# Performance work log

Hardware: AMD Instinct MI355X
Metric: run time of the kernel (lower is better)

Reference implementation:

```python
"""Two-layer hybrid streaming-encoder trunk with parallel head groups per layer.

Each layer: pre-RMSNorm -> ONE combined input projection whose columns are split
into a chunked-band relative-bias attention group (8 heads x 64, QK-norm) and a
chunked gMLP spatial-gating group (8 channel groups x 64) -> per-group output
RMSNorm -> concatenation -> ONE output projection -> residual; then pre-RMSNorm
SwiGLU FFN -> residual. All mixing is chunk-causal with CHUNK = 64 frames.

Inputs:  x (BATCH, SEQ, D_MODEL) float32 plus per-layer parameters stacked on a
         leading DEPTH axis.
Output:  (BATCH, SEQ, D_MODEL)
"""
import jax, jax.numpy as jnp
from jax import lax

D_MODEL = 1024
BATCH = 8
SEQ = 2048
DEPTH = 2

CHUNK = 64
MIX_WIDTH = D_MODEL
ATT_HEADS = 8
HEAD_DIM = 64
ATT_WIDTH = ATT_HEADS * HEAD_DIM
LEFT_CHUNKS = 8
BAND = (LEFT_CHUNKS + 1) * CHUNK
MAX_REL = 2 * CHUNK
GMLP_WIDTH = MIX_WIDTH - ATT_WIDTH
GMLP_GROUPS = 8
GMLP_GROUP_DIM = GMLP_WIDTH // GMLP_GROUPS
GMLP_BLOCK = 128
D_FF = ((8 * D_MODEL // 3 + 255) // 256) * 256
IN_WIDTH = 3 * ATT_WIDTH + 2 * GMLP_WIDTH
EPS = 1e-6
NEG_INF = -1e30


def rmsnorm(x, g):
    x32 = x.astype(jnp.float32)
    y = x32 * lax.rsqrt(jnp.mean(x32 * x32, axis=-1, keepdims=True) + EPS)
    return (y * g.astype(jnp.float32)).astype(x.dtype)


def band_attention(q, k, v, q_g, k_g, rel_table):
    """Chunked attention: each chunk of CHUNK queries attends to its own chunk and
    the LEFT_CHUNKS previous chunks. q,k,v: (B, S, ATT_WIDTH). rel_table: (H, 2*MAX_REL+1)."""
    B, S, _ = q.shape
    nc = S // CHUNK
    shp = (B, nc, CHUNK, ATT_HEADS, HEAD_DIM)
    q = rmsnorm(q.reshape(shp), q_g)
    k = rmsnorm(k.reshape(shp), k_g)
    v = v.reshape(shp)
    pad = ((0, 0), (LEFT_CHUNKS, 0), (0, 0), (0, 0), (0, 0))
    kp = jnp.pad(k, pad)
    vp = jnp.pad(v, pad)
    k_band = jnp.concatenate([kp[:, j:j + nc] for j in range(LEFT_CHUNKS + 1)], axis=2)
    v_band = jnp.concatenate([vp[:, j:j + nc] for j in range(LEFT_CHUNKS + 1)], axis=2)
    scores = jnp.einsum('bnqhd,bnkhd->bhnqk', q, k_band).astype(jnp.float32) * (HEAD_DIM ** -0.5)
    q_pos = LEFT_CHUNKS * CHUNK + jnp.arange(CHUNK)[:, None]
    k_pos = jnp.arange(BAND)[None, :]
    rel_idx = jnp.clip(q_pos - k_pos, -MAX_REL, MAX_REL) + MAX_REL
    bias = rel_table[:, rel_idx].astype(jnp.float32)
    scores = scores + bias[None, :, None, :, :]
    key_chunk = jnp.arange(nc)[:, None] - LEFT_CHUNKS + (jnp.arange(BAND) // CHUNK)[None, :]
    valid = key_chunk >= 0
    scores = jnp.where(valid[None, None, :, None, :], scores, NEG_INF)
    p = jax.nn.softmax(scores, axis=-1).astype(v.dtype)
    out = jnp.einsum('bhnqk,bnkhd->bnqhd', p, v_band)
    return out.reshape(B, S, ATT_WIDTH)


def spatial_gating(u, vg, norm_g, w_s, b_s):
    """gMLP spatial gating unit over blocks of GMLP_BLOCK positions, per channel group.
    u, vg: (B, S, GMLP_WIDTH); w_s: (G, T, T); b_s: (G, T)."""
    B, S, _ = u.shape
    nb = S // GMLP_BLOCK
    u = jax.nn.gelu(u)
    vg = rmsnorm(jax.nn.gelu(vg), norm_g)
    vg = vg.reshape(B, nb, GMLP_BLOCK, GMLP_GROUPS, GMLP_GROUP_DIM)
    t = jnp.arange(GMLP_BLOCK)
    mask = (t[:, None] // CHUNK) >= (t[None, :] // CHUNK)
    w = jnp.where(mask[None], w_s, jnp.zeros_like(w_s))
    mixed = jnp.einsum('gts,bnsgc->bntgc', w, vg) + b_s.T[None, None, :, :, None]
    return u * mixed.reshape(B, S, GMLP_WIDTH)


def setup_inputs(seed: int = 0) -> dict:
    key = jax.random.key(seed)
    ks = jax.random.split(key, 16)
    f32 = jnp.float32
    nrm = lambda k, shp, s: jax.random.normal(k, shp, f32) * s
    return {
        "x": nrm(ks[0], (BATCH, SEQ, D_MODEL), 1.0),
        "mix_norm_g": 1.0 + nrm(ks[1], (DEPTH, D_MODEL), 0.02),
        "w_in": nrm(ks[2], (DEPTH, D_MODEL, IN_WIDTH), D_MODEL ** -0.5),
        "q_norm_g": 1.0 + nrm(ks[3], (DEPTH, HEAD_DIM), 0.02),
        "k_norm_g": 1.0 + nrm(ks[4], (DEPTH, HEAD_DIM), 0.02),
        "rel_bias": nrm(ks[5], (DEPTH, ATT_HEADS, 2 * MAX_REL + 1), 0.1),
        "sgu_norm_g": 1.0 + nrm(ks[6], (DEPTH, GMLP_WIDTH), 0.02),
        "w_spatial": nrm(ks[7], (DEPTH, GMLP_GROUPS, GMLP_BLOCK, GMLP_BLOCK), 0.5 * GMLP_BLOCK ** -0.5),
        "b_spatial": 1.0 + nrm(ks[8], (DEPTH, GMLP_GROUPS, GMLP_BLOCK), 0.01),
        "att_out_norm_g": 1.0 + nrm(ks[9], (DEPTH, ATT_WIDTH), 0.02),
        "gmlp_out_norm_g": 1.0 + nrm(ks[10], (DEPTH, GMLP_WIDTH), 0.02),
        "w_out": nrm(ks[11], (DEPTH, MIX_WIDTH, D_MODEL), MIX_WIDTH ** -0.5),
        "ffn_norm_g": 1.0 + nrm(ks[12], (DEPTH, D_MODEL), 0.02),
        "w_ffn_in": nrm(ks[13], (DEPTH, D_MODEL, 2 * D_FF), D_MODEL ** -0.5),
        "w_ffn_out": nrm(ks[14], (DEPTH, D_FF, D_MODEL), D_FF ** -0.5),
    }


def reference(x, mix_norm_g, w_in, q_norm_g, k_norm_g, rel_bias, sgu_norm_g, w_spatial,
              b_spatial, att_out_norm_g, gmlp_out_norm_g, w_out, ffn_norm_g, w_ffn_in,
              w_ffn_out):
    split_pts = [ATT_WIDTH, 2 * ATT_WIDTH, 3 * ATT_WIDTH, 3 * ATT_WIDTH + GMLP_WIDTH]
    for l in range(DEPTH):
        h = rmsnorm(x, mix_norm_g[l])
        proj = jnp.einsum('bsd,de->bse', h, w_in[l])
        q, k, v, u, vg = jnp.split(proj, split_pts, axis=-1)
        a = band_attention(q, k, v, q_norm_g[l], k_norm_g[l], rel_bias[l])
        g = spatial_gating(u, vg, sgu_norm_g[l], w_spatial[l], b_spatial[l])
        mix = jnp.concatenate([rmsnorm(a, att_out_norm_g[l]),
                               rmsnorm(g, gmlp_out_norm_g[l])], axis=-1)
        x = x + jnp.einsum('bse,ed->bsd', mix, w_out[l])
        h = rmsnorm(x, ffn_norm_g[l])
        gate, up = jnp.split(jnp.einsum('bsd,df->bsf', h, w_ffn_in[l]), 2, axis=-1)
        x = x + jnp.einsum('bsf,fd->bsd', jax.nn.silu(gate) * up, w_ffn_out[l])
    return x
```

## Files before the change

kernel.hip:

```cpp
#include <hip/hip_runtime.h>
#include <hip/hip_cooperative_groups.h>
#include <cstdio>
#include <cstdint>
namespace cg = cooperative_groups;
namespace pg8 {
#define PG8_LAS __attribute__((address_space(3)))
typedef unsigned short bf16_t;
typedef short bf16x8 __attribute__((ext_vector_type(8)));
typedef float f32x4 __attribute__((ext_vector_type(4)));
typedef unsigned u32x4 __attribute__((ext_vector_type(4)));
constexpr int BM = 256, BK = 64, HALF = 128, HTB = HALF * BK * 2  , STAGE_BYTES = 8 * HTB, NXCD = 8, WGM = 8;

__host__ __device__ __forceinline__ int lds_byte(int r, int c) { const int st = (r >> 4) * 2 + (c >> 5), rr = r & 15, cc = c & 31, ob = rr * 64 + cc * 2; return st * 1024 + (ob ^ (((ob >> 9) & 1) << 5)); }
__host__ __device__ __forceinline__ void stage_rc(int b, int& R, int& C) { const int st = b / 1024, sb = b % 1024, swz = sb ^ (((sb >> 9) & 1) << 5); R = (st >> 1) * 16 + swz / 64; C = (st & 1) * 32 + (swz % 64) / 2; }
__host__ __device__ __forceinline__ int perm32(int rho) { const int n = rho >> 4, i = rho & 15; return 8 * (i >> 2) + 4 * n + (i & 3); }

struct Unit { int pm, pn; };
struct Gemm { const bf16_t* A; const bf16_t* Bt; int M, N, K; };

struct StaticOrder {
    int nM, nN, nwg, G, c;
    __host__ __device__ void init(int M, int N, int G_, int c_) { nM = M / BM; nN = N / BM; nwg = nM * nN; G = G_; c = c_; }
    __host__ __device__ bool next(int i, Unit& u) const {
        const long L = (long)i * G + c; if (L >= nwg) return false;
        int wgid = (int)L; { const int q = nwg / NXCD, r = nwg % NXCD, xcd = wgid % NXCD, off = wgid / NXCD; wgid = (xcd < r ? xcd * (q + 1) : r * (q + 1) + (xcd - r) * q) + off; }
        const int nig = WGM * nN, gid = wgid / nig, fm = gid * WGM, gsz = (nM - fm) < WGM ? (nM - fm) : WGM;
        u.pm = fm + ((wgid % nig) % gsz); u.pn = (wgid % nig) / gsz; return true;
    }
    __device__ __forceinline__ void a_ready(const Unit&) const {}
    __device__ __forceinline__ void done(const Unit&) const {}
};

__device__ __forceinline__ unsigned cvt_pk_bf16(float lo, float hi) { unsigned r; asm volatile("v_cvt_pk_bf16_f32 %0, %1, %2" : "=v"(r) : "v"(lo), "v"(hi)); return r; }
typedef float f32x2 __attribute__((ext_vector_type(2)));
constexpr float RMS_EPS = 1e-6f;
constexpr float LOG2E = 1.4426950408889634f;
constexpr float QSCALE = 0.125f * 1.4426950408889634f;
__device__ __forceinline__ float gelu_tanh(float x) {
    const float z2 = x * (1.5957691216057308f + 0.07135481627260025f * x * x);
    const float e = __builtin_amdgcn_exp2f(-LOG2E * z2);
    return x * __builtin_amdgcn_rcpf(1.0f + e);
}
__device__ __forceinline__ float row_rs(const float* rowss, int row) {
    const f32x4* pr = (const f32x4*)(rowss + (size_t)row * 16);
    const f32x4 a = pr[0], b = pr[1], c = pr[2], d = pr[3];
    const float ss = ((a[0] + a[1]) + (a[2] + a[3])) + ((b[0] + b[1]) + (b[2] + b[3])) + ((c[0] + c[1]) + (c[2] + c[3])) + ((d[0] + d[1]) + (d[2] + d[3]));
    return __builtin_amdgcn_rsqf(ss * (1.0f / 1024.0f) + RMS_EPS);
}
struct EpiInProj {
    static constexpr bool PERM = true, AFTER_DRAIN = false;
    bf16_t* P; const float* rowss; float* vgss; const float* qg; const float* kg;
    __device__ __forceinline__ void operator()(const f32x4 (&acc)[2][2][4][2], const Unit& u, int wr, int wc, int fr, int fq) const {
        const int region = u.pn >> 1, half = u.pn & 1;
        const int lcol = region * 512 + half * 256 + wc * 64 + fq * 8;
        float gq[2][8];
#pragma unroll
        for (int bj = 0; bj < 2; ++bj)
#pragma unroll
            for (int e = 0; e < 8; ++e) gq[bj][e] = 1.f;
        if (region < 2) { const float* g = region == 0 ? qg : kg; const float sc = region == 0 ? QSCALE : 1.f;
#pragma unroll
            for (int bj = 0; bj < 2; ++bj)
#pragma unroll
                for (int e = 0; e < 8; ++e) gq[bj][e] = g[bj * 32 + fq * 8 + e] * sc; }
#pragma unroll
        for (int ai = 0; ai < 2; ++ai)
#pragma unroll
            for (int m = 0; m < 4; ++m) {
                const int row = u.pm * BM + ai * HALF + wr * 64 + m * 16 + fr;
                const float s = row_rs(rowss, row);
                float v[2][8];
#pragma unroll
                for (int bj = 0; bj < 2; ++bj)
#pragma unroll
                    for (int n = 0; n < 2; ++n)
#pragma unroll
                        for (int i = 0; i < 4; ++i) v[bj][4 * n + i] = acc[ai][bj][m][n][i] * s;
                if (region < 2) {
                    float q = 0.f;
#pragma unroll
                    for (int bj = 0; bj < 2; ++bj)
#pragma unroll
                        for (int e = 0; e < 8; ++e) q += v[bj][e] * v[bj][e];
                    q += __shfl_xor(q, 16); q += __shfl_xor(q, 32);
                    const float r = __builtin_amdgcn_rsqf(q * (1.0f / 64.0f) + RMS_EPS);
#pragma unroll
                    for (int bj = 0; bj < 2; ++bj)
#pragma unroll
                        for (int e = 0; e < 8; ++e) v[bj][e] = v[bj][e] * r * gq[bj][e];
                } else if (region >= 3) {
#pragma unroll
                    for (int bj = 0; bj < 2; ++bj)
#pragma unroll
                        for (int e = 0; e < 8; ++e) v[bj][e] = gelu_tanh(v[bj][e]);
                    if (region == 4) {
                        float q = 0.f;
#pragma unroll
                        for (int bj = 0; bj < 2; ++bj)
#pragma unroll
                            for (int e = 0; e < 8; ++e) q += v[bj][e] * v[bj][e];
                        q += __shfl_xor(q, 16); q += __shfl_xor(q, 32);
                        if (fq == 0) vgss[(size_t)row * 8 + half * 4 + wc] = q;
                    }
                }
                bf16_t* rowp = P + (size_t)row * 2560 + lcol;
#pragma unroll
                for (int bj = 0; bj < 2; ++bj) { u32x4 w; w.x = cvt_pk_bf16(v[bj][0], v[bj][1]); w.y = cvt_pk_bf16(v[bj][2], v[bj][3]); w.z = cvt_pk_bf16(v[bj][4], v[bj][5]); w.w = cvt_pk_bf16(v[bj][6], v[bj][7]);
                    *(u32x4*)(rowp + bj * 32) = w; }
            }
    }
};
struct EpiResid {
    static constexpr bool PERM = true, AFTER_DRAIN = false;
    const float* base; float* out; bf16_t* xb; float* rowss;
    __device__ __forceinline__ void operator()(const f32x4 (&acc)[2][2][4][2], const Unit& u, int wr, int wc, int fr, int fq) const {
        const int col0 = u.pn * BM + wc * 32 + 8 * fq;
#pragma unroll
        for (int ai = 0; ai < 2; ++ai)
#pragma unroll
            for (int m = 0; m < 4; ++m) {
                const int row = u.pm * BM + ai * HALF + wr * 64 + m * 16 + fr;
                const size_t off = (size_t)row * 1024 + col0;
                float q = 0.f;
#pragma unroll
                for (int bj = 0; bj < 2; ++bj) {
                    const f32x4 b0 = *(const f32x4*)(base + off + bj * HALF), b1 = *(const f32x4*)(base + off + bj * HALF + 4);
                    const f32x4 v0 = acc[ai][bj][m][0] + b0, v1 = acc[ai][bj][m][1] + b1;
                    *(f32x4*)(out + off + bj * HALF) = v0; *(f32x4*)(out + off + bj * HALF + 4) = v1;
                    u32x4 w; w.x = cvt_pk_bf16(v0[0], v0[1]); w.y = cvt_pk_bf16(v0[2], v0[3]); w.z = cvt_pk_bf16(v1[0], v1[1]); w.w = cvt_pk_bf16(v1[2], v1[3]);
                    *(u32x4*)(xb + off + bj * HALF) = w;
                    q += (v0[0] * v0[0] + v0[1] * v0[1]) + (v0[2] * v0[2] + v0[3] * v0[3]) + (v1[0] * v1[0] + v1[1] * v1[1]) + (v1[2] * v1[2] + v1[3] * v1[3]);
                }
                q += __shfl_xor(q, 16); q += __shfl_xor(q, 32);
                if (fq == 0) rowss[(size_t)row * 16 + u.pn * 4 + wc] = q;
            }
    }
};
struct EpiSwiGLU {
    static constexpr bool PERM = true, AFTER_DRAIN = false;
    bf16_t* H; const float* rowss;
    __device__ __forceinline__ void operator()(const f32x4 (&acc)[2][2][4][2], const Unit& u, int wr, int wc, int fr, int fq) const {
        const int col0 = u.pn * 128 + wc * 32 + 8 * fq;
#pragma unroll
        for (int ai = 0; ai < 2; ++ai)
#pragma unroll
            for (int m = 0; m < 4; ++m) {
                const int row = u.pm * BM + ai * HALF + wr * 64 + m * 16 + fr;
                const float s = row_rs(rowss, row);
                float h[8];
#pragma unroll
                for (int n = 0; n < 2; ++n)
#pragma unroll
                    for (int i = 0; i < 4; ++i) { const float g = acc[ai][0][m][n][i] * s, up = acc[ai][1][m][n][i] * s;
                        h[4 * n + i] = g * __builtin_amdgcn_rcpf(1.0f + __builtin_amdgcn_exp2f(-LOG2E * g)) * up; }
                u32x4 w; w.x = cvt_pk_bf16(h[0], h[1]); w.y = cvt_pk_bf16(h[2], h[3]); w.z = cvt_pk_bf16(h[4], h[5]); w.w = cvt_pk_bf16(h[6], h[7]);
                *(u32x4*)(H + (size_t)row * 2816 + col0) = w;
            }
    }
};
template <class Epi, class Sched, bool ALIGN_EPI = false, bool SP2 = false>
__device__ __forceinline__ void gemm_phase(PG8_LAS unsigned char* lds, const Gemm g, const Sched& S, const Epi& E) {
    int tid_l = threadIdx.x; asm volatile("" : "+v"(tid_l));
    const int tid = tid_l, wid = __builtin_amdgcn_readfirstlane(tid >> 6), lane = tid & 63, wr = wid >> 2, wc = wid & 3, fr = lane & 15, fq = lane >> 4;
    const int K = g.K, nt = K / BK;
    unsigned voffA[2], voffB[2];
#pragma unroll
    for (int i = 0; i < 2; ++i) { int R, C; stage_rc(tid * 16 + i * 8192, R, C); const int Rb = Epi::PERM ? ((R & ~31) + perm32(R & 31)) : R;
        voffA[i] = (unsigned)(R * K + C) * 2u; voffB[i] = (unsigned)(Rb * K + C) * 2u; }
    const size_t kstep = (size_t)(BK * 2);
    const size_t hstep = (size_t)HALF * K * 2;
    const size_t tstep = 2 * hstep;
    const unsigned ldsw = (unsigned)wid * 1024u;
    const int aoff = lds_byte(wr * 64 + fr, fq * 8), boff = lds_byte(wc * 32 + fr, fq * 8);
#define PG8_SA(b, h) (((b) * 2 + (h)) * HTB)
#define PG8_SB(b, h) ((4 + (b) * 2 + (h)) * HTB)
#define PG8_STAGE(bufoff, gbase, voff) do { _Pragma("unroll") for (int _i = 0; _i < 2; ++_i) \
        __builtin_amdgcn_global_load_lds((const unsigned*)((const char*)(gbase) + (voff)[_i]), (PG8_LAS unsigned*)(lds + (bufoff) + ldsw + _i * 8192), 16, 0, 0); } while (0)
#define PG8_LDA(dst, b, h) do { _Pragma("unroll") for (int m = 0; m < 4; ++m) _Pragma("unroll") for (int k = 0; k < 2; ++k) dst[m][k] = *(const PG8_LAS bf16x8*)(lds + PG8_SA(b, h) + aoff + m * 2048 + k * 1024); } while (0)
#define PG8_LDB(dst, b, h) do { _Pragma("unroll") for (int n = 0; n < 2; ++n) _Pragma("unroll") for (int k = 0; k < 2; ++k) dst[n][k] = *(const PG8_LAS bf16x8*)(lds + PG8_SB(b, h) + boff + n * 2048 + k * 1024); } while (0)
#define PG8_MMA(ai, bj, At, Bt) do { __builtin_amdgcn_s_setprio(1); _Pragma("unroll") for (int m = 0; m < 4; ++m) _Pragma("unroll") for (int n = 0; n < 2; ++n) _Pragma("unroll") for (int k = 0; k < 2; ++k) \
        acc[ai][bj][m][n] = __builtin_amdgcn_mfma_f32_16x16x32_bf16(Bt[n][k], At[m][k], acc[ai][bj][m][n], 0, 0, 0); __builtin_amdgcn_s_setprio(0); } while (0)
#define PG8_WAIT_V(n) asm volatile("s_waitcnt vmcnt(" #n ")" ::: "memory")
#define PG8_WAIT_L(n) asm volatile("s_waitcnt lgkmcnt(" #n ")" ::: "memory")
#define PG8_BAR __builtin_amdgcn_s_barrier()
#define PG8_SCHED __builtin_amdgcn_sched_barrier(0)
    Unit cur, nxt; int ui = 0;
    if (!S.next(0, cur)) return;
    f32x4 acc[2][2][4][2];
#pragma unroll
    for (int a = 0; a < 2; ++a)
#pragma unroll
        for (int b = 0; b < 2; ++b)
#pragma unroll
            for (int m = 0; m < 4; ++m)
#pragma unroll
                for (int n = 0; n < 2; ++n) acc[a][b][m][n] = (f32x4){0.f, 0.f, 0.f, 0.f};
    bf16x8 At[4][2], B0[2][2], B1[2][2];
    const char* cA = (const char*)g.A + (size_t)cur.pm * tstep; const char* cB = (const char*)g.Bt + (size_t)cur.pn * tstep;
    S.a_ready(cur);
    if constexpr (SP2) {
        PG8_STAGE(PG8_SB(0, 0), cB, voffB); PG8_STAGE(PG8_SB(0, 1), cB + hstep, voffB); PG8_STAGE(PG8_SA(0, 0), cA, voffA); PG8_STAGE(PG8_SA(0, 1), cA + hstep, voffA);
        if (wr == 1) PG8_BAR;
        PG8_WAIT_V(2); PG8_BAR;
        PG8_STAGE(PG8_SB(1, 0), cB + kstep, voffB); PG8_STAGE(PG8_SA(1, 0), cA + kstep, voffA); PG8_STAGE(PG8_SB(1, 1), cB + hstep + kstep, voffB);
        PG8_WAIT_V(6); PG8_BAR;
    } else {
        PG8_STAGE(PG8_SB(0, 0), cB, voffB); PG8_STAGE(PG8_SA(0, 0), cA, voffA); PG8_STAGE(PG8_SB(0, 1), cB + hstep, voffB); PG8_STAGE(PG8_SA(0, 1), cA + hstep, voffA);
        if (wr == 1) PG8_BAR;
        PG8_WAIT_V(4); PG8_BAR;
        PG8_STAGE(PG8_SB(1, 0), cB + kstep, voffB); PG8_STAGE(PG8_SA(1, 0), cA + kstep, voffA); PG8_STAGE(PG8_SB(1, 1), cB + hstep + kstep, voffB);
        PG8_WAIT_V(6); PG8_BAR;
    }
    for (;;) {
        const bool has_next = S.next(ui + 1, nxt);
        const char* nA = has_next ? (const char*)g.A + (size_t)nxt.pm * tstep : cA; const char* nB = has_next ? (const char*)g.Bt + (size_t)nxt.pn * tstep : cB;
        for (int t = 0; t < nt; t += 2) {
            const bool last = (t == nt - 2);
            const char* a1 = cA + (size_t)(t + 1) * kstep;
            const char* a2 = last ? nA : cA + (size_t)(t + 2) * kstep; const char* b2 = last ? nB : cB + (size_t)(t + 2) * kstep;
            const char* a3 = a2 + kstep; const char* b3 = b2 + kstep;
            if (last && has_next) S.a_ready(nxt);
            if constexpr (SP2) {
            PG8_LDB(B0, 0, 0); PG8_LDB(B1, 0, 1); PG8_SCHED; PG8_LDA(At, 0, 0); PG8_STAGE(PG8_SA(1, 1), a1 + hstep, voffA);
            PG8_WAIT_V(8); PG8_WAIT_L(0); PG8_BAR; PG8_MMA(0, 0, At, B0); PG8_MMA(0, 1, At, B1); PG8_BAR; PG8_SCHED;
            PG8_LDA(At, 0, 1); PG8_STAGE(PG8_SB(0, 0), b2, voffB); PG8_STAGE(PG8_SB(0, 1), b2 + hstep, voffB); PG8_STAGE(PG8_SA(0, 0), a2, voffA);
            PG8_WAIT_V(8); PG8_WAIT_L(0); PG8_BAR; PG8_MMA(1, 0, At, B0); PG8_MMA(1, 1, At, B1); PG8_BAR; PG8_SCHED;
            PG8_LDB(B0, 1, 0); PG8_LDB(B1, 1, 1); PG8_SCHED; PG8_LDA(At, 1, 0); PG8_STAGE(PG8_SA(0, 1), a2 + hstep, voffA);
            PG8_WAIT_V(8); PG8_WAIT_L(0); PG8_BAR; PG8_MMA(0, 0, At, B0); PG8_MMA(0, 1, At, B1); PG8_BAR; PG8_SCHED;
            PG8_LDA(At, 1, 1); PG8_STAGE(PG8_SB(1, 0), b3, voffB); PG8_STAGE(PG8_SB(1, 1), b3 + hstep, voffB); PG8_STAGE(PG8_SA(1, 0), a3, voffA);
            PG8_WAIT_V(8); PG8_WAIT_L(0); PG8_BAR; PG8_MMA(1, 0, At, B0); PG8_MMA(1, 1, At, B1); PG8_BAR; PG8_SCHED;
            } else {
            PG8_LDB(B0, 0, 0); PG8_SCHED; PG8_LDA(At, 0, 0); PG8_STAGE(PG8_SA(1, 1), a1 + hstep, voffA);
            PG8_WAIT_L(8); PG8_BAR; PG8_WAIT_L(0); PG8_MMA(0, 0, At, B0); PG8_BAR; PG8_SCHED;
            PG8_LDB(B1, 0, 1); PG8_STAGE(PG8_SB(0, 0), b2, voffB);
            PG8_BAR; PG8_WAIT_L(0); PG8_MMA(0, 1, At, B1); PG8_BAR;
            PG8_LDA(At, 0, 1); PG8_STAGE(PG8_SA(0, 0), a2, voffA);
            PG8_BAR; PG8_WAIT_L(0); PG8_MMA(1, 0, At, B0); PG8_BAR; PG8_SCHED;
            PG8_STAGE(PG8_SB(0, 1), b2 + hstep, voffB);
            PG8_WAIT_V(6); PG8_BAR; PG8_MMA(1, 1, At, B1); PG8_BAR;
            PG8_LDB(B0, 1, 0); PG8_SCHED; PG8_LDA(At, 1, 0); PG8_STAGE(PG8_SA(0, 1), a2 + hstep, voffA);
            PG8_WAIT_L(8); PG8_BAR; PG8_WAIT_L(0); PG8_MMA(0, 0, At, B0); PG8_BAR; PG8_SCHED;
            PG8_LDB(B1, 1, 1); PG8_STAGE(PG8_SB(1, 0), b3, voffB);
            PG8_BAR; PG8_WAIT_L(0); PG8_MMA(0, 1, At, B1); PG8_BAR;
            PG8_LDA(At, 1, 1); PG8_STAGE(PG8_SA(1, 0), a3, voffA);
            PG8_BAR; PG8_WAIT_L(0); PG8_MMA(1, 0, At, B0); PG8_BAR; PG8_SCHED;
            PG8_STAGE(PG8_SB(1, 1), b3 + hstep, voffB);
            PG8_WAIT_V(6); PG8_BAR; PG8_MMA(1, 1, At, B1); PG8_BAR;
            }
        }
        if constexpr (ALIGN_EPI) { if (wr == 0) PG8_BAR; }
        if constexpr (!Epi::AFTER_DRAIN) { E(acc, cur, wr, wc, fr, fq); S.done(cur); }
        if (!has_next) break;
#pragma unroll
        for (int a = 0; a < 2; ++a)
#pragma unroll
            for (int b = 0; b < 2; ++b)
#pragma unroll
                for (int m = 0; m < 4; ++m)
#pragma unroll
                    for (int n = 0; n < 2; ++n) acc[a][b][m][n] = (f32x4){0.f, 0.f, 0.f, 0.f};
        cur = nxt; cA = nA; cB = nB; ++ui;
        if constexpr (ALIGN_EPI) { if (wr == 1) PG8_BAR; }
    }
    PG8_WAIT_V(0);
    if constexpr (!ALIGN_EPI) { if (wr == 0) PG8_BAR; }
    PG8_BAR;
    if constexpr (Epi::AFTER_DRAIN) { E.fused(acc, cur, wr, wc, fr, fq, lds, wid, lane); S.done(cur); }
#undef PG8_SA
#undef PG8_SB
#undef PG8_STAGE
#undef PG8_LDA
#undef PG8_LDB
#undef PG8_MMA
#undef PG8_WAIT_V
#undef PG8_WAIT_L
#undef PG8_BAR
#undef PG8_SCHED
}
}
constexpr int NB = 8, SEQ = 2048, DM = 1024, M = NB * SEQ, NIN = 2560, DFF = 2816, NFF2 = 2 * DFF, DEPTH = 2;
constexpr int NWAVES = 8;
constexpr size_t MiB = 1u << 20;
constexpr size_t WS_ROWSS = 1 * MiB;
constexpr size_t WS_VGSS = 2 * MiB;
constexpr size_t WS_WSP = 3 * MiB;
constexpr size_t WS_W0 = 4 * MiB, WS_WSTRIDE = 24 * MiB;
constexpr size_t WOFF_IN = 0, WOFF_OUT = 5 * MiB, WOFF_FIN = 7 * MiB, WOFF_FOUT = 18 * MiB;
constexpr size_t WS_XB = 52 * MiB;
constexpr size_t WS_PROJ = 84 * MiB;
constexpr size_t WS_MIX = 164 * MiB;
constexpr size_t WS_HID = 84 * MiB;
constexpr size_t WS_END = 196 * MiB;
constexpr int LDS_BYTES = 147456;

#define GAS __attribute__((address_space(1)))
#define LAS __attribute__((address_space(3)))
typedef unsigned short bf16;
typedef unsigned v4u __attribute__((ext_vector_type(4)));
typedef float f32x4 __attribute__((ext_vector_type(4)));
__device__ __forceinline__ unsigned f2bf(float f) { unsigned u = __builtin_bit_cast(unsigned, f); return (u + 0x7fffu + ((u >> 16) & 1u)) >> 16; }
__device__ __forceinline__ unsigned pk2(float lo, float hi) { return f2bf(lo) | (f2bf(hi) << 16); }
__device__ __forceinline__ float bf2f(bf16 v) { return __builtin_bit_cast(float, (unsigned)v << 16); }
__device__ __forceinline__ float wave_sum(float v) {
#pragma unroll
    for (int o = 1; o < 64; o <<= 1) v += __shfl_xor(v, o);
    return v;
}
#define LDS_WAIT() asm volatile("s_waitcnt lgkmcnt(0)" ::: "memory")

typedef short tp_s16x4 __attribute__((ext_vector_type(4)));
__device__ __forceinline__ void p0_transpose_item(const float* W, int K, int N, bf16* WT, int k0, int n0, int prow0, int prow1, const float* gk, LAS unsigned char* scr, int lane) {
    const int lr = lane >> 4, n4 = (lane & 15) * 4;
    f32x4 v[16];
#pragma unroll
    for (int i = 0; i < 16; ++i) v[i] = *(const f32x4*)(W + (size_t)(k0 + 4 * i + lr) * N + n0 + n4);
#pragma unroll
    for (int i = 0; i < 16; ++i) { const int k = 4 * i + lr; const float gg = gk ? gk[k0 + k] : 1.f;
        unsigned long long w = (unsigned long long)pk2(v[i].x * gg, v[i].y * gg) | ((unsigned long long)pk2(v[i].z * gg, v[i].w * gg) << 32);
        *(LAS unsigned long long*)(scr + k * 128 + ((n4 * 2) ^ (((k >> 1) & 1) << 6))) = w; }
    asm volatile("" ::: "memory");
    const int hh = lane >> 5, g2 = (lane >> 4) & 1, i16 = lane & 15, qq = i16 >> 2, p4 = i16 & 3;
#pragma unroll
    for (int j = 0; j < 8; ++j) { const int c = 2 * (j >> 1) + hh, nb = 32 * (j & 1) + 16 * g2;
        const int a0 = (8 * c + qq) * 128 + (((nb + 4 * p4) * 2) ^ ((qq >> 1) << 6));
        const tp_s16x4 lo = __builtin_bit_cast(tp_s16x4, __builtin_amdgcn_ds_read_tr16_b64_v4i16((LAS tp_s16x4*)(scr + a0)));
        const tp_s16x4 hi4 = __builtin_bit_cast(tp_s16x4, __builtin_amdgcn_ds_read_tr16_b64_v4i16((LAS tp_s16x4*)(scr + a0 + 4 * 128)));
        typedef short s16x8_t __attribute__((ext_vector_type(8)));
        const s16x8_t o = (s16x8_t){lo[0], lo[1], lo[2], lo[3], hi4[0], hi4[1], hi4[2], hi4[3]};
        const int prow = ((j & 1) ? prow1 : prow0) + 16 * g2 + i16;
        *(s16x8_t*)(WT + (size_t)prow * K + k0 + 8 * c) = o; }
    LDS_WAIT(); asm volatile("" ::: "memory");
}
__host__ __device__ __forceinline__ int map_in(int n) { const int T = n >> 8, nn = n & 255; return 256 * T + 128 * ((nn >> 5) & 1) + 32 * (nn >> 6) + (nn & 31); }
__host__ __device__ __forceinline__ int map_fin(int n) { return n < DFF ? 256 * (n >> 7) + (n & 127) : 256 * ((n - DFF) >> 7) + 128 + ((n - DFF) & 127); }

typedef GAS unsigned gu32;
#define RLX_AGENT __ATOMIC_RELAXED, __HIP_MEMORY_SCOPE_AGENT
constexpr int MISC_OFF = LDS_BYTES - 64;
constexpr size_t WS_BAR = 0;
constexpr size_t BAR_ZERO_BYTES = 16384;
#define XB_TMO      128
#define XB_XCNT(j)  (256  + 64 * (j))
#define XB_XSUB(j)  (1280 + 64 * (j))
// ... 16 lines not shown

__device__ __forceinline__ XcdBarrier xcd_barrier_post(unsigned* bar, volatile LAS unsigned* st) {
    XcdBarrier b; b.bar = bar; b.x = xb_xcc_id(); b.st = st;
    if (threadIdx.x == 0) (void)xb_add(&bar[XB_XCNT(b.x)], 1u);
    return b;
}
__device__ __forceinline__ void xcd_barrier_complete(unsigned* bar, unsigned x, unsigned& nloc, unsigned& nx) {
    const unsigned G = gridDim.x * gridDim.y * gridDim.z;
    unsigned sum, cnt, mine, sp = 0u;
    for (;;) {
        sum = 0u; cnt = 0u; mine = 0u;
#pragma unroll
        for (unsigned j = 0; j < 16; ++j) { const unsigned c = xb_ld(&bar[XB_XCNT(j)]); sum += c; cnt += (c > 0u) ? 1u : 0u; mine = (j == x) ? c : mine; }
        if (sum == G) break;
        __builtin_amdgcn_s_sleep(1);
        if ((++sp & 255u) == 0u) { if (xb_ld(&bar[XB_TMO])) break; if (sp > XB_SPIN_CAP) { atomicAdd(&bar[XB_TMO], 1u); break; } }
    }
    nloc = mine > 0u ? mine : 1u; nx = cnt > 0u ? cnt : 1u;
}

__device__ __forceinline__ void xcd_barrier(const XcdBarrier& b) {
    asm volatile("s_waitcnt vmcnt(0)" ::: "memory");
    __syncthreads();
    if (threadIdx.x == 0) {
        unsigned* bar = b.bar;
        __builtin_amdgcn_s_waitcnt(0);
        unsigned nloc = b.st[0], nx = b.st[1];
        if (nloc == 0u) { xcd_barrier_complete(bar, b.x, nloc, nx); b.st[0] = nloc; b.st[1] = nx; }
        const unsigned old = xb_add(&bar[XB_XSUB(b.x)], 1u);
        const unsigned gen = old / nloc;
        if (old + 1u == (gen + 1u) * nloc) {
            __builtin_amdgcn_fence(__ATOMIC_RELEASE, "agent");
            asm volatile("s_waitcnt vmcnt(0)" ::: "memory");
            const unsigned og = xb_add(&bar[XB_TOP], 1u);
            const unsigned tg = og / nx;
            if (og + 1u == (tg + 1u) * nx) xb_add(&bar[XB_TOPGEN], 1u);
            else XB_SPIN(xb_ld(&bar[XB_TOPGEN]) == tg, bar);
            __builtin_amdgcn_fence(__ATOMIC_ACQUIRE, "agent");
            xb_add(&bar[XB_XGEN(b.x)], 1u);
            asm volatile("s_waitcnt vmcnt(0)" ::: "memory");
        } else {
            XB_SPIN(xb_ld(&bar[XB_XGEN(b.x)]) == gen, bar);
            __builtin_amdgcn_fence(__ATOMIC_ACQUIRE, "agent");
            asm volatile("s_waitcnt vmcnt(0)" ::: "memory");
        }
    }
    __syncthreads();
}

#define GRID_BAR() do { XcdBarrier bar_; bar_.bar = (unsigned*)(kargs_ws() + WS_BAR); bar_.x = xb_xcc_id(); bar_.st = (volatile LAS unsigned*)(lds + MISC_OFF); xcd_barrier(bar_); } while (0)
struct Args { const float* in[15]; float* out; unsigned char* ws; };
typedef const __attribute__((address_space(4))) Args CArgs;
__device__ __forceinline__ CArgs* kargs();
__device__ __forceinline__ unsigned char* kargs_ws();
__device__ __forceinline__ CArgs* kargs() { CArgs* p = (CArgs*)__builtin_amdgcn_kernarg_segment_ptr(); asm volatile("" : "+s"(p)); return p; }
__device__ __forceinline__ unsigned char* kargs_ws() { return kargs()->ws; }

__device__ __forceinline__ void prologue(CArgs* a, LAS unsigned char* lds, int wave, int lane) {
    LAS unsigned char* scr = lds + wave * 16384;
    const int gw = blockIdx.x * NWAVES + wave, NGW = gridDim.x * NWAVES;
    constexpr int I_IN = (DM / 64) * (NIN / 64), I_OUT = (DM / 64) * (DM / 64), I_FIN = (DM / 64) * (NFF2 / 64), I_FOUT = (DFF / 64) * (DM / 64);
    constexpr int I_LAYER = I_IN + I_OUT + I_FIN + I_FOUT;
    for (int it = gw; it < DEPTH * I_LAYER; it += NGW) {
        const int l = it / I_LAYER; int r = it % I_LAYER;
        unsigned char* wb = a->ws + WS_W0 + (size_t)l * WS_WSTRIDE;
        if (r < I_IN) { const int nblk = NIN / 64, kb = r / nblk, nb = r % nblk;
            p0_transpose_item(a->in[2] + (size_t)l * DM * NIN, DM, NIN, (bf16*)(wb + WOFF_IN), 64 * kb, 64 * nb, map_in(64 * nb), map_in(64 * nb + 32), a->in[1] + l * DM, scr, lane); continue; } r -= I_IN;
        if (r < I_OUT) { const int nblk = DM / 64, kb = r / nblk, nb = r % nblk;
            p0_transpose_item(a->in[11] + (size_t)l * DM * DM, DM, DM, (bf16*)(wb + WOFF_OUT), 64 * kb, 64 * nb, 64 * nb, 64 * nb + 32, nullptr, scr, lane); continue; } r -= I_OUT;
        if (r < I_FIN) { const int nblk = NFF2 / 64, kb = r / nblk, nb = r % nblk;
            p0_transpose_item(a->in[13] + (size_t)l * DM * NFF2, DM, NFF2, (bf16*)(wb + WOFF_FIN), 64 * kb, 64 * nb, map_fin(64 * nb), map_fin(64 * nb + 32), a->in[12] + l * DM, scr, lane); continue; } r -= I_FIN;
        { const int nblk = DM / 64, kb = r / nblk, nb = r % nblk;
            p0_transpose_item(a->in[14] + (size_t)l * DFF * DM, DFF, DM, (bf16*)(wb + WOFF_FOUT), 64 * kb, 64 * nb, 64 * nb, 64 * nb + 32, nullptr, scr, lane); }
    }
    float* rowss = (float*)(a->ws + WS_ROWSS); bf16* xb = (bf16*)(a->ws + WS_XB);
    for (int m = gw; m < M; m += NGW) {
        const f32x4* xr = (const f32x4*)(a->in[0] + (size_t)m * DM) + lane;
        unsigned long long* o8 = (unsigned long long*)(xb + (size_t)m * DM) + lane;
        float s = 0.f;
#pragma unroll
        for (int j = 0; j < 4; ++j) { const f32x4 v = xr[64 * j]; s += (v.x * v.x + v.y * v.y) + (v.z * v.z + v.w * v.w);
            o8[64 * j] = (unsigned long long)pk2(v.x, v.y) | ((unsigned long long)pk2(v.z, v.w) << 32); }
        s = wave_sum(s);
        if (lane < 16) rowss[(size_t)m * 16 + lane] = lane == 0 ? s : 0.f;
    }
    { const float* wsp = a->in[7]; bf16* o = (bf16*)(a->ws + WS_WSP); const int gt = blockIdx.x * 512 + threadIdx.x, NT = gridDim.x * 512;
      for (int i = gt; i < DEPTH * 8 * 128 * 128; i += NT) { const int s = i & 127, t = (i >> 7) & 127; o[i] = (bf16)(((t >> 6) >= (s >> 6)) ? f2bf(wsp[i]) : 0u); } }
}

__device__ __forceinline__ void mixer_naive(CArgs* a, int l, LAS unsigned char* lds, int wave, int lane) {
    const bf16* P = (const bf16*)(a->ws + WS_PROJ); bf16* MIX = (bf16*)(a->ws + WS_MIX);
    const float* vgss = (const float*)(a->ws + WS_VGSS); const bf16* wsp = (const bf16*)(a->ws + WS_WSP) + (size_t)l * 8 * 128 * 128;
    const float* rel = a->in[5] + (size_t)l * 8 * 257; const float* sgu_g = a->in[6] + l * 512; const float* bsp = a->in[8] + l * 8 * 128;
    const float* ag = a->in[9] + l * 512; const float* gg = a->in[10] + l * 512;
    LAS float* red = (LAS float*)lds;
    for (int tok = blockIdx.x; tok < M; tok += gridDim.x) {
        const int b = tok / SEQ, t = tok % SEQ, c = t >> 6;
        const int h = wave;
        const float q = bf2f(P[(size_t)tok * NIN + h * 64 + lane]);
        float mx = -INFINITY, lsum = 0.f, o = 0.f;
        const int k0 = (c >= 8 ? c - 8 : 0) * 64, k1 = c * 64 + 63;
        for (int kt = k0; kt <= k1; ++kt) {
            const size_t kr = (size_t)(b * SEQ + kt) * NIN;
            float s = wave_sum(q * bf2f(P[kr + 512 + h * 64 + lane]));
            int d = t - kt; d = d < -128 ? -128 : (d > 128 ? 128 : d);
            s += rel[h * 257 + d + 128] * pg8::LOG2E;
            const float mn = fmaxf(mx, s), al = __builtin_amdgcn_exp2f(mx - mn), p = __builtin_amdgcn_exp2f(s - mn);
            lsum = lsum * al + p; o = o * al + p * bf2f(P[kr + 1024 + h * 64 + lane]); mx = mn;
        }
        o = o / lsum;
        const int g = wave, nb = t >> 7, tp = t & 127, ns = tp < 64 ? 64 : 128;
        float mixd = 0.f;
        for (int s = 0; s < ns; ++s) {
            const int srow = b * SEQ + nb * 128 + s;
            const f32x4* pv = (const f32x4*)(vgss + (size_t)srow * 8); const f32x4 p0 = pv[0], p1 = pv[1];
            const float rs = __builtin_amdgcn_rsqf((((p0[0] + p0[1]) + (p0[2] + p0[3])) + ((p1[0] + p1[1]) + (p1[2] + p1[3]))) * (1.0f / 512.0f) + pg8::RMS_EPS);
            mixd += bf2f(wsp[(g * 128 + tp) * 128 + s]) * (bf2f(P[(size_t)srow * NIN + 2048 + g * 64 + lane]) * rs * sgu_g[g * 64 + lane]);
        }
        const float gv = bf2f(P[(size_t)tok * NIN + 1536 + g * 64 + lane]) * (mixd + bsp[g * 128 + tp]);
        const float so = wave_sum(o * o), sg = wave_sum(gv * gv);
        __syncthreads();
        if (lane == 0) { red[wave] = so; red[8 + wave] = sg; }
        __syncthreads();
        float ta = 0.f, tg = 0.f;
#pragma unroll
        for (int w = 0; w < 8; ++w) { ta += red[w]; tg += red[8 + w]; }
        const float ra = __builtin_amdgcn_rsqf(ta * (1.0f / 512.0f) + pg8::RMS_EPS), rg = __builtin_amdgcn_rsqf(tg * (1.0f / 512.0f) + pg8::RMS_EPS);
        MIX[(size_t)tok * DM + h * 64 + lane] = (bf16)f2bf(o * ra * ag[h * 64 + lane]);
        MIX[(size_t)tok * DM + 512 + g * 64 + lane] = (bf16)f2bf(gv * rg * gg[g * 64 + lane]);
    }
    __syncthreads();
}

#ifndef FAST_MIXER
#define FAST_MIXER 1
#endif
#ifndef PHM
#define PHM 31
#endif
#ifndef REPM
#define REPM 0
#endif
#define REPEAT(bit) for (int rep_ = 0; rep_ < (((REPM) >> (bit)) & 1) + 1; ++rep_)
namespace mx {
typedef float f32x16 __attribute__((ext_vector_type(16)));
typedef short bf16x8 __attribute__((ext_vector_type(8)));
typedef short s16x4 __attribute__((ext_vector_type(4)));
typedef unsigned u32x2 __attribute__((ext_vector_type(2)));
constexpr int TBL_OFF = 131072;
constexpr int RS_OFF = TBL_OFF + 8 * 260 * 4 + 4096;
constexpr int RED_OFF = TBL_OFF + 8 * 260 * 4;
__device__ __forceinline__ int crow(int r, int hi) { return (r & 3) + 8 * (r >> 2) + 4 * hi; }
__device__ __forceinline__ int vimg(int row, int chunk) { return row * 128 + ((chunk * 16) ^ (((row >> 1) & 1) << 6)); }
__device__ __forceinline__ s16x4 tr64(LAS unsigned char* p) { return __builtin_bit_cast(s16x4, __builtin_amdgcn_ds_read_tr16_b64_v4i16((LAS s16x4*)p)); }
__device__ __forceinline__ bf16x8 cat8(s16x4 a, s16x4 b) { return (bf16x8){a[0], a[1], a[2], a[3], b[0], b[1], b[2], b[3]}; }
__device__ __forceinline__ unsigned cvtpk(float lo, float hi) { unsigned r; asm("v_cvt_pk_bf16_f32 %0, %1, %2" : "=v"(r) : "v"(lo), "v"(hi)); return r; }
#define MX_FENCE() asm volatile("" ::: "memory")

__device__ __forceinline__ void attn_task(const bf16* P, int b, int c, int h, LAS unsigned char* wl, const LAS float* tbl, int lane, f32x16 (&o)[2][2]) {
    const int r32 = lane & 31, hi = lane >> 5;
    const size_t tok0 = (size_t)b * SEQ + c * 64;
    bf16x8 qf[2][4];
#pragma unroll
    for (int qt = 0; qt < 2; ++qt)
#pragma unroll
        for (int d0 = 0; d0 < 4; ++d0) qf[qt][d0] = *(const bf16x8*)(P + (tok0 + 32 * qt + r32) * NIN + h * 64 + d0 * 16 + hi * 8);
#pragma unroll
// ... 142 lines not shown
    for (int tt = 0; tt < 2; ++tt) { float ss = 0.f;
#pragma unroll
        for (int r = 0; r < 16; ++r) ss += o[tt][0][r] * o[tt][0][r] + o[tt][1][r] * o[tt][1][r];
        ss += __shfl_xor(ss, 32);
        if (hi == 0) red[wave * 64 + tt * 32 + r32] = ss; }
    __syncthreads();
#pragma unroll
    for (int tt = 0; tt < 2; ++tt) { float tot = 0.f;
#pragma unroll
        for (int w = 0; w < 8; ++w) tot += red[w * 64 + tt * 32 + r32];
        const float rn = __builtin_amdgcn_rsqf(tot * (1.0f / 512.0f) + pg8::RMS_EPS);
#pragma unroll
        for (int ct = 0; ct < 2; ++ct)
#pragma unroll
            for (int rg = 0; rg < 4; ++rg) { const int ch = 32 * ct + 8 * rg + 4 * hi; const f32x4 gv = *(const f32x4*)(gain + ch);
                u32x2 w; w.x = cvtpk(o[tt][ct][4 * rg + 0] * rn * gv[0], o[tt][ct][4 * rg + 1] * rn * gv[1]); w.y = cvtpk(o[tt][ct][4 * rg + 2] * rn * gv[2], o[tt][ct][4 * rg + 3] * rn * gv[3]);
                *(u32x2*)(dst + (size_t)(32 * tt + r32) * DM + ch) = w; } }
}

__device__ __forceinline__ void mixer_fast(CArgs* a, int l, LAS unsigned char* lds, int wave, int lane) {
    const bf16* P = (const bf16*)(a->ws + WS_PROJ); bf16* MIX = (bf16*)(a->ws + WS_MIX);
    const float* vgss = (const float*)(a->ws + WS_VGSS); const bf16* wsp_l = (const bf16*)(a->ws + WS_WSP) + (size_t)l * 8 * 128 * 128;
    const float* rel = a->in[5] + (size_t)l * 8 * 257; const float* sgu_g = a->in[6] + l * 512; const float* bsp_l = a->in[8] + l * 8 * 128;
    const float* ag = a->in[9] + l * 512; const float* gg = a->in[10] + l * 512;
    LAS float* tbl = (LAS float*)(lds + TBL_OFF); LAS float* red = (LAS float*)(lds + RED_OFF); LAS float* rstab = (LAS float*)(lds + RS_OFF);
    for (int i = threadIdx.x; i < 8 * 257; i += NWAVES * 64) { const int h = i / 257, k = i % 257; tbl[h * 260 + k] = rel[i] * pg8::LOG2E; }
    __syncthreads();
    LAS unsigned char* wl = lds + wave * 16384;
    for (int u = blockIdx.x; u < NB * (SEQ / 64); u += gridDim.x) {
        const int b = u & 7, c = u >> 3;
        const size_t tok0 = (size_t)b * SEQ + c * 64;
        if (threadIdx.x < 128) {
            const size_t srow = (size_t)b * SEQ + (c >> 1) * 128 + threadIdx.x;
            const f32x4 p0 = *(const f32x4*)(vgss + srow * 8), p1 = *(const f32x4*)(vgss + srow * 8 + 4);
            rstab[threadIdx.x] = __builtin_amdgcn_rsqf((((p0[0] + p0[1]) + (p0[2] + p0[3])) + ((p1[0] + p1[1]) + (p1[2] + p1[3]))) * (1.0f / 512.0f) + pg8::RMS_EPS); }
        f32x16 o[2][2];
        REPEAT(7) attn_task(P, b, c, wave, wl, tbl + wave * 260, lane, o);
        norm_store(o, red, wave, lane, ag + wave * 64, MIX + tok0 * DM + wave * 64);
        REPEAT(8) sgu_task(P, rstab, wsp_l, sgu_g, bsp_l, b, c, wave, wl, lane, o);
        norm_store(o, red + 512, wave, lane, gg + wave * 64, MIX + tok0 * DM + 512 + wave * 64);
    }
    __syncthreads();
}
}

__global__ void __launch_bounds__(NWAVES * 64, 2) fwd_megakernel(Args a_unused) {
    extern __shared__ __attribute__((aligned(16))) unsigned char lds_raw[];
    LAS unsigned char* lds = (LAS unsigned char*)lds_raw;
    if (threadIdx.x < 16) ((LAS unsigned*)(lds + MISC_OFF))[threadIdx.x] = 0u;
    __syncthreads();
    (void)xcd_barrier_post((unsigned*)(kargs_ws() + WS_BAR), (volatile LAS unsigned*)(lds + MISC_OFF));
    { const int tid = threadIdx.x, lane = tid & 63, wave = __builtin_amdgcn_readfirstlane(tid >> 6);
      REPEAT(0) prologue(kargs(), lds, wave, lane); }
    GRID_BAR();
#if (REPM >> 6) & 1
    for (int i_ = 0; i_ < 10; ++i_) GRID_BAR();
#endif
#pragma nounroll
    for (int l = 0; l < DEPTH; ++l) {
#if PHM & 1
        REPEAT(1) {
            CArgs* a = kargs(); unsigned char* ws = a->ws; unsigned char* wb = ws + WS_W0 + (size_t)l * WS_WSTRIDE;
            pg8::Gemm g{(const bf16*)(ws + WS_XB), (const bf16*)(wb + WOFF_IN), M, NIN, DM}; pg8::StaticOrder S; S.init(M, NIN, (int)gridDim.x, (int)blockIdx.x);
            pg8::EpiInProj E{(bf16*)(ws + WS_PROJ), (const float*)(ws + WS_ROWSS), (float*)(ws + WS_VGSS), a->in[3] + l * 64, a->in[4] + l * 64};
            pg8::gemm_phase<pg8::EpiInProj, pg8::StaticOrder, true, true>(lds, g, S, E);
        }
#endif
        GRID_BAR();
#if PHM & 2
        REPEAT(2) { int tid = threadIdx.x; asm volatile("" : "+v"(tid)); const int lane = tid & 63, wave = __builtin_amdgcn_readfirstlane(tid >> 6);
#if FAST_MIXER
          mx::mixer_fast(kargs(), l, lds, wave, lane);
#else
          mixer_naive(kargs(), l, lds, wave, lane);
#endif
        }
#endif
        GRID_BAR();
#if PHM & 4
        REPEAT(3) {
            CArgs* a = kargs(); unsigned char* ws = a->ws; unsigned char* wb = ws + WS_W0 + (size_t)l * WS_WSTRIDE; float* xo = a->out;
            float* xw = (((REPM >> 3) & 1) && rep_ == 0) ? (float*)(ws + 84 * MiB) : xo;
            pg8::Gemm g{(const bf16*)(ws + WS_MIX), (const bf16*)(wb + WOFF_OUT), M, DM, DM}; pg8::StaticOrder S; S.init(M, DM, (int)gridDim.x, (int)blockIdx.x);
            pg8::EpiResid E{l == 0 ? a->in[0] : (const float*)xo, xw, (bf16*)(ws + WS_XB), (float*)(ws + WS_ROWSS)};
            pg8::gemm_phase<pg8::EpiResid, pg8::StaticOrder, true, true>(lds, g, S, E);
        }
#endif
        GRID_BAR();
#if PHM & 8
        REPEAT(4) {
            CArgs* a = kargs(); unsigned char* ws = a->ws; unsigned char* wb = ws + WS_W0 + (size_t)l * WS_WSTRIDE;
            pg8::Gemm g{(const bf16*)(ws + WS_XB), (const bf16*)(wb + WOFF_FIN), M, NFF2, DM}; pg8::StaticOrder S; S.init(M, NFF2, (int)gridDim.x, (int)blockIdx.x);
            pg8::EpiSwiGLU E{(bf16*)(ws + WS_HID), (const float*)(ws + WS_ROWSS)};
            pg8::gemm_phase<pg8::EpiSwiGLU, pg8::StaticOrder, true, true>(lds, g, S, E);
        }
#endif
        GRID_BAR();
#if PHM & 16
        REPEAT(5) {
            CArgs* a = kargs(); unsigned char* ws = a->ws; unsigned char* wb = ws + WS_W0 + (size_t)l * WS_WSTRIDE; float* xo = a->out;
            float* xw = (((REPM >> 5) & 1) && rep_ == 0) ? (float*)(ws + 192 * MiB) : xo;
            pg8::Gemm g{(const bf16*)(ws + WS_HID), (const bf16*)(wb + WOFF_FOUT), M, DM, DFF}; pg8::StaticOrder S; S.init(M, DM, (int)gridDim.x, (int)blockIdx.x);
            pg8::EpiResid E{xo, xw, (bf16*)(ws + WS_XB), (float*)(ws + WS_ROWSS)};
            pg8::gemm_phase<pg8::EpiResid, pg8::StaticOrder, true, true>(lds, g, S, E);
        }
#endif
        if (l + 1 < DEPTH) GRID_BAR();
    }
}

extern "C" void kernel_launch(void* const* d_in, const int* in_sizes, int n_in, void* d_out, int out_size, void* d_ws, size_t ws_size, hipStream_t stream) {
    static int grid = 0;
    if (grid == 0) {
        if (n_in != 15 || in_sizes[0] != M * DM || out_size != M * DM || ws_size < WS_END) { fprintf(stderr, "kernel_launch: unexpected shapes (n_in %d, ws %zu)\n", n_in, ws_size); grid = -1; return; }
        int dev = 0, cus = 0, per_cu = 0;
        hipGetDevice(&dev); hipDeviceGetAttribute(&cus, hipDeviceAttributeMultiprocessorCount, dev);
        if (hipFuncSetAttribute((const void*)fwd_megakernel, hipFuncAttributeMaxDynamicSharedMemorySize, LDS_BYTES) != hipSuccess) { fprintf(stderr, "kernel_launch: hipFuncSetAttribute failed\n"); grid = -1; return; }
        if (hipOccupancyMaxActiveBlocksPerMultiprocessor(&per_cu, (const void*)fwd_megakernel, NWAVES * 64, LDS_BYTES) != hipSuccess || per_cu < 1) { fprintf(stderr, "kernel_launch: occupancy query failed (%d)\n", per_cu); (void)hipGetLastError(); per_cu = 1; }
        grid = cus * (per_cu > 1 ? 1 : per_cu);
    }
    if (grid < 0) return;
    if (hipMemsetAsync((char*)d_ws + WS_BAR, 0, BAR_ZERO_BYTES, stream) != hipSuccess) { fprintf(stderr, "kernel_launch: hipMemsetAsync failed\n"); return; }
    Args a{};
    for (int i = 0; i < 15; ++i) a.in[i] = (const float*)d_in[i];
    a.out = (float*)d_out; a.ws = (unsigned char*)d_ws;
    void* args[] = {&a};
    hipError_t e = hipLaunchCooperativeKernel((const void*)fwd_megakernel, dim3(grid), dim3(NWAVES * 64), args, LDS_BYTES, stream);
    if (e != hipSuccess) fprintf(stderr, "cooperative launch failed: %s (grid %d)\n", hipGetErrorString(e), grid);
}
```

Before: 1.067 ms.

## Preload residual into accumulators and reduce row sum-of-squares in LDS

The residual GEMM epilogues now initialise the accumulators from the residual base tensor before the K loop instead of adding it afterwards. The per-row sum-of-squares partials are reduced across waves through LDS, so rowss shrinks from 16 to 4 floats per row, and the SwiGLU and prep readers are updated to match. The final layer's FFN output skips writing the bf16 copy of x, and the residual phases move to a drain-after epilogue with ALIGN_EPI off. This trims global traffic and epilogue work but adds an LDS barrier and hard-requires a 256-CU grid.

```diff
diff --git a/kernel.hip b/kernel.hip
--- a/kernel.hip
+++ b/kernel.hip
@@ -42,13 +42,11 @@
     return x * __builtin_amdgcn_rcpf(1.0f + e);
 }
 __device__ __forceinline__ float row_rs(const float* rowss, int row) {
-    const f32x4* pr = (const f32x4*)(rowss + (size_t)row * 16);
-    const f32x4 a = pr[0], b = pr[1], c = pr[2], d = pr[3];
-    const float ss = ((a[0] + a[1]) + (a[2] + a[3])) + ((b[0] + b[1]) + (b[2] + b[3])) + ((c[0] + c[1]) + (c[2] + c[3])) + ((d[0] + d[1]) + (d[2] + d[3]));
-    return __builtin_amdgcn_rsqf(ss * (1.0f / 1024.0f) + RMS_EPS);
+    const f32x4 a = *(const f32x4*)(rowss + (size_t)row * 4);
+    return __builtin_amdgcn_rsqf(((a[0] + a[1]) + (a[2] + a[3])) * (1.0f / 1024.0f) + RMS_EPS);
 }
 struct EpiInProj {
-    static constexpr bool PERM = true, AFTER_DRAIN = false;
+    static constexpr bool PERM = true, AFTER_DRAIN = false, INIT = false;
     bf16_t* P; const float* rowss; float* vgss; const float* qg; const float* kg;
     __device__ __forceinline__ void operator()(const f32x4 (&acc)[2][2][4][2], const Unit& u, int wr, int wc, int fr, int fq) const {
         const int region = u.pn >> 1, half = u.pn & 1;
@@ -111,33 +109,45 @@
     }
 };
 struct EpiResid {
-    static constexpr bool PERM = true, AFTER_DRAIN = false;
-    const float* base; float* out; bf16_t* xb; float* rowss;
-    __device__ __forceinline__ void operator()(const f32x4 (&acc)[2][2][4][2], const Unit& u, int wr, int wc, int fr, int fq) const {
+    static constexpr bool PERM = true, AFTER_DRAIN = true, INIT = true;
+    const float* base; float* out; bf16_t* xb; float* rowss; int write_xb;
+    __device__ __forceinline__ void init(f32x4 (&acc)[2][2][4][2], const Unit& u, int wr, int wc, int fr, int fq) const {
         const int col0 = u.pn * BM + wc * 32 + 8 * fq;
 #pragma unroll
         for (int ai = 0; ai < 2; ++ai)
 #pragma unroll
+            for (int m = 0; m < 4; ++m) { const size_t off = (size_t)(u.pm * BM + ai * HALF + wr * 64 + m * 16 + fr) * 1024 + col0;
+#pragma unroll
+                for (int bj = 0; bj < 2; ++bj) { acc[ai][bj][m][0] = *(const f32x4*)(base + off + bj * HALF); acc[ai][bj][m][1] = *(const f32x4*)(base + off + bj * HALF + 4); } }
+    }
+    __device__ __forceinline__ void fused(f32x4 (&acc)[2][2][4][2], const Unit& u, int wr, int wc, int fr, int fq, PG8_LAS unsigned char* lds, int wid, int lane) const {
+        PG8_LAS float* part = (PG8_LAS float*)lds;
+        const int col0 = u.pn * BM + wc * 32 + 8 * fq;
+#pragma unroll
+        for (int ai = 0; ai < 2; ++ai)
+#pragma unroll
             for (int m = 0; m < 4; ++m) {
-                const int row = u.pm * BM + ai * HALF + wr * 64 + m * 16 + fr;
-                const size_t off = (size_t)row * 1024 + col0;
+                const int rl = ai * HALF + wr * 64 + m * 16 + fr;
+                const size_t off = (size_t)(u.pm * BM + rl) * 1024 + col0;
                 float q = 0.f;
 #pragma unroll
                 for (int bj = 0; bj < 2; ++bj) {
-                    const f32x4 b0 = *(const f32x4*)(base + off + bj * HALF), b1 = *(const f32x4*)(base + off + bj * HALF + 4);
-                    const f32x4 v0 = acc[ai][bj][m][0] + b0, v1 = acc[ai][bj][m][1] + b1;
+                    const f32x4 v0 = acc[ai][bj][m][0], v1 = acc[ai][bj][m][1];
                     *(f32x4*)(out + off + bj * HALF) = v0; *(f32x4*)(out + off + bj * HALF + 4) = v1;
-                    u32x4 w; w.x = cvt_pk_bf16(v0[0], v0[1]); w.y = cvt_pk_bf16(v0[2], v0[3]); w.z = cvt_pk_bf16(v1[0], v1[1]); w.w = cvt_pk_bf16(v1[2], v1[3]);
-                    *(u32x4*)(xb + off + bj * HALF) = w;
+                    if (write_xb) { u32x4 w; w.x = cvt_pk_bf16(v0[0], v0[1]); w.y = cvt_pk_bf16(v0[2], v0[3]); w.z = cvt_pk_bf16(v1[0], v1[1]); w.w = cvt_pk_bf16(v1[2], v1[3]);
+                        *(u32x4*)(xb + off + bj * HALF) = w; }
                     q += (v0[0] * v0[0] + v0[1] * v0[1]) + (v0[2] * v0[2] + v0[3] * v0[3]) + (v1[0] * v1[0] + v1[1] * v1[1]) + (v1[2] * v1[2] + v1[3] * v1[3]);
                 }
                 q += __shfl_xor(q, 16); q += __shfl_xor(q, 32);
-                if (fq == 0) rowss[(size_t)row * 16 + u.pn * 4 + wc] = q;
+                if (fq == 0) part[rl * 4 + wc] = q;
             }
+        asm volatile("s_waitcnt lgkmcnt(0)" ::: "memory"); __builtin_amdgcn_s_barrier(); asm volatile("" ::: "memory");
+        const int t = wid * 64 + lane;
+        if (t < 256) { const f32x4 p = *(const PG8_LAS f32x4*)(part + t * 4); rowss[(size_t)(u.pm * BM + t) * 4 + u.pn] = (p[0] + p[1]) + (p[2] + p[3]); }
     }
 };
 struct EpiSwiGLU {
-    static constexpr bool PERM = true, AFTER_DRAIN = false;
+    static constexpr bool PERM = true, AFTER_DRAIN = false, INIT = false;
     bf16_t* H; const float* rowss;
     __device__ __forceinline__ void operator()(const f32x4 (&acc)[2][2][4][2], const Unit& u, int wr, int wc, int fr, int fq) const {
         const int col0 = u.pn * 128 + wc * 32 + 8 * fq;
@@ -187,6 +197,8 @@
     Unit cur, nxt; int ui = 0;
     if (!S.next(0, cur)) return;
     f32x4 acc[2][2][4][2];
+    if constexpr (Epi::INIT) E.init(acc, cur, wr, wc, fr, fq);
+    else {
 #pragma unroll
     for (int a = 0; a < 2; ++a)
 #pragma unroll
@@ -195,6 +207,7 @@
             for (int m = 0; m < 4; ++m)
 #pragma unroll
                 for (int n = 0; n < 2; ++n) acc[a][b][m][n] = (f32x4){0.f, 0.f, 0.f, 0.f};
+    }
     bf16x8 At[4][2], B0[2][2], B1[2][2];
     const char* cA = (const char*)g.A + (size_t)cur.pm * tstep; const char* cB = (const char*)g.Bt + (size_t)cur.pn * tstep;
     S.a_ready(cur);
@@ -251,6 +264,8 @@
         if constexpr (ALIGN_EPI) { if (wr == 0) PG8_BAR; }
         if constexpr (!Epi::AFTER_DRAIN) { E(acc, cur, wr, wc, fr, fq); S.done(cur); }
         if (!has_next) break;
+        if constexpr (Epi::INIT) E.init(acc, nxt, wr, wc, fr, fq);
+        else {
 #pragma unroll
         for (int a = 0; a < 2; ++a)
 #pragma unroll
@@ -259,6 +274,7 @@
                 for (int m = 0; m < 4; ++m)
 #pragma unroll
                     for (int n = 0; n < 2; ++n) acc[a][b][m][n] = (f32x4){0.f, 0.f, 0.f, 0.f};
+        }
         cur = nxt; cA = nA; cB = nB; ++ui;
         if constexpr (ALIGN_EPI) { if (wr == 1) PG8_BAR; }
     }
@@ -441,7 +457,7 @@
         for (int j = 0; j < 4; ++j) { const f32x4 v = xr[64 * j]; s += (v.x * v.x + v.y * v.y) + (v.z * v.z + v.w * v.w);
             o8[64 * j] = (unsigned long long)pk2(v.x, v.y) | ((unsigned long long)pk2(v.z, v.w) << 32); }
         s = wave_sum(s);
-        if (lane < 16) rowss[(size_t)m * 16 + lane] = lane == 0 ? s : 0.f;
+        if (lane < 4) rowss[(size_t)m * 4 + lane] = lane == 0 ? s : 0.f;
     }
     { const float* wsp = a->in[7]; bf16* o = (bf16*)(a->ws + WS_WSP); const int gt = blockIdx.x * 512 + threadIdx.x, NT = gridDim.x * 512;
       for (int i = gt; i < DEPTH * 8 * 128 * 128; i += NT) { const int s = i & 127, t = (i >> 7) & 127; o[i] = (bf16)(((t >> 6) >= (s >> 6)) ? f2bf(wsp[i]) : 0u); } }
@@ -750,8 +766,8 @@
             CArgs* a = kargs(); unsigned char* ws = a->ws; unsigned char* wb = ws + WS_W0 + (size_t)l * WS_WSTRIDE; float* xo = a->out;
             float* xw = (((REPM >> 3) & 1) && rep_ == 0) ? (float*)(ws + 84 * MiB) : xo;
             pg8::Gemm g{(const bf16*)(ws + WS_MIX), (const bf16*)(wb + WOFF_OUT), M, DM, DM}; pg8::StaticOrder S; S.init(M, DM, (int)gridDim.x, (int)blockIdx.x);
-            pg8::EpiResid E{l == 0 ? a->in[0] : (const float*)xo, xw, (bf16*)(ws + WS_XB), (float*)(ws + WS_ROWSS)};
-            pg8::gemm_phase<pg8::EpiResid, pg8::StaticOrder, true, true>(lds, g, S, E);
+            pg8::EpiResid E{l == 0 ? a->in[0] : (const float*)xo, xw, (bf16*)(ws + WS_XB), (float*)(ws + WS_ROWSS), 1};
+            pg8::gemm_phase<pg8::EpiResid, pg8::StaticOrder, false, true>(lds, g, S, E);
         }
 #endif
         GRID_BAR();
@@ -769,8 +785,8 @@
             CArgs* a = kargs(); unsigned char* ws = a->ws; unsigned char* wb = ws + WS_W0 + (size_t)l * WS_WSTRIDE; float* xo = a->out;
             float* xw = (((REPM >> 5) & 1) && rep_ == 0) ? (float*)(ws + 192 * MiB) : xo;
             pg8::Gemm g{(const bf16*)(ws + WS_HID), (const bf16*)(wb + WOFF_FOUT), M, DM, DFF}; pg8::StaticOrder S; S.init(M, DM, (int)gridDim.x, (int)blockIdx.x);
-            pg8::EpiResid E{xo, xw, (bf16*)(ws + WS_XB), (float*)(ws + WS_ROWSS)};
-            pg8::gemm_phase<pg8::EpiResid, pg8::StaticOrder, true, true>(lds, g, S, E);
+            pg8::EpiResid E{xo, xw, (bf16*)(ws + WS_XB), (float*)(ws + WS_ROWSS), l + 1 < DEPTH ? 1 : 0};
+            pg8::gemm_phase<pg8::EpiResid, pg8::StaticOrder, false, true>(lds, g, S, E);
         }
 #endif
         if (l + 1 < DEPTH) GRID_BAR();
@@ -786,6 +802,7 @@
         if (hipFuncSetAttribute((const void*)fwd_megakernel, hipFuncAttributeMaxDynamicSharedMemorySize, LDS_BYTES) != hipSuccess) { fprintf(stderr, "kernel_launch: hipFuncSetAttribute failed\n"); grid = -1; return; }
         if (hipOccupancyMaxActiveBlocksPerMultiprocessor(&per_cu, (const void*)fwd_megakernel, NWAVES * 64, LDS_BYTES) != hipSuccess || per_cu < 1) { fprintf(stderr, "kernel_launch: occupancy query failed (%d)\n", per_cu); (void)hipGetLastError(); per_cu = 1; }
         grid = cus * (per_cu > 1 ? 1 : per_cu);
+        if (grid != 256) { fprintf(stderr, "kernel_launch: built for a 256-CU device (one 256x256 unit per workgroup in the N = 1024 phases); got %d\n", grid); grid = -1; return; }
     }
     if (grid < 0) return;
     if (hipMemsetAsync((char*)d_ws + WS_BAR, 0, BAR_ZERO_BYTES, stream) != hipSuccess) { fprintf(stderr, "kernel_launch: hipMemsetAsync failed\n"); return; }
```

Measured after the change: 1.023 ms. 1.04x faster.
